# Performance work log

Measured on AMD Instinct MI355X. Metric: run time of the kernel, lower is better.

## Reference

```python
"""Hybrid bidirectional encoder trunk: DEPTH layers of parallel head groups (grouped-query attention with qk-RMSNorm and 2-D axial rotary | differential attention with partial rotary), dense SwiGLU FFN, adaLN shift/scale/gate conditioning, and a final conditioned RMSNorm.
The same parameter arrays are applied to two request groups.
Inputs: x_prompt (BATCH, SEQ, D_MODEL), x_sample (DEC_BATCH, DEC_SEQ, D_MODEL), c_prompt (BATCH, D_MODEL), c_sample (DEC_BATCH, D_MODEL); per-layer weights stacked on a leading DEPTH axis.
Outputs: (y_prompt (BATCH, SEQ, D_MODEL), y_sample (DEC_BATCH, DEC_SEQ, D_MODEL)).
"""
import math
import jax, jax.numpy as jnp
from jax import lax

D_MODEL = 1024
BATCH = 2
SEQ = 16384
DEPTH = 2
DEC_BATCH = 1
DEC_SEQ = 16384

HEAD_DIM = 64
A_HEADS = 8
A_KV_HEADS = 2
A_GROUP = A_HEADS // A_KV_HEADS
B_HEADS = 4
B_V_DIM = 2 * HEAD_DIM
A_WIDTH = A_HEADS * HEAD_DIM
B_WIDTH = B_HEADS * B_V_DIM
MIX_WIDTH = A_WIDTH + B_WIDTH
A_Q = A_HEADS * HEAD_DIM
A_KV = A_KV_HEADS * HEAD_DIM
B_QK = B_HEADS * 2 * HEAD_DIM
B_V = B_HEADS * B_V_DIM
IN_WIDTH = A_Q + 2 * A_KV + 2 * B_QK + B_V
SPLIT_POINTS = (A_Q, A_Q + A_KV, A_Q + 2 * A_KV, A_Q + 2 * A_KV + B_QK, A_Q + 2 * A_KV + 2 * B_QK)
D_FF = -(-8 * D_MODEL // (3 * 256)) * 256
GRID_W = 64
AXIAL_THETA = 10000.0
ROPE_THETA = 500000.0
PARTIAL_ROT = HEAD_DIM // 4
Q_BLOCK = 128
NORM_EPS = 1e-6


def rms_norm(x, g):
    xf = x.astype(jnp.float32)
    y = xf * lax.rsqrt(jnp.mean(xf * xf, axis=-1, keepdims=True) + NORM_EPS)
    return (y * g.astype(jnp.float32)).astype(x.dtype)


def rope_tables(pos, dim, theta):
    inv = 1.0 / (theta ** (jnp.arange(0, dim, 2, dtype=jnp.float32) / dim))
    ang = pos.astype(jnp.float32)[:, None] * inv[None, :]
    return (jnp.cos(ang), jnp.sin(ang))


def rotate(x, cos, sin):
    half = x.shape[-1] // 2
    xf = x.astype(jnp.float32)
    x1, x2 = xf[..., :half], xf[..., half:]
    c = cos[:, None, :]
    s = sin[:, None, :]
    return jnp.concatenate([x1 * c - x2 * s, x1 * s + x2 * c], axis=-1).astype(x.dtype)


def axial_rope(x, tabs):
    cos_r, sin_r, cos_c, sin_c = tabs
    half = HEAD_DIM // 2
    return jnp.concatenate([rotate(x[..., :half], cos_r, sin_r), rotate(x[..., half:], cos_c, sin_c)], axis=-1)


def partial_rope(x, cos, sin):
    return jnp.concatenate([rotate(x[..., :PARTIAL_ROT], cos, sin), x[..., PARTIAL_ROT:]], axis=-1)


def sweep_query_blocks(fn, qs):
    b, s = qs[0].shape[:2]
    nb = s // Q_BLOCK
    blocks = tuple(jnp.moveaxis(q.reshape((b, nb, Q_BLOCK) + q.shape[2:]), 1, 0) for q in qs)
    out = lax.map(fn, blocks)
    out = jnp.moveaxis(out, 0, 1)
    return out.reshape((b, s) + out.shape[3:])


def gqa_attention(q, k, v):
    scale = HEAD_DIM ** -0.5

    def block(qs):
        (qb,) = qs
        sc = jnp.einsum("bqkgd,bskd->bkgqs", qb, k).astype(jnp.float32) * scale
        p = jax.nn.softmax(sc, axis=-1).astype(v.dtype)
        return jnp.einsum("bkgqs,bskd->bqkgd", p, v)

    return sweep_query_blocks(block, (q,))


def diff_attention(q1, q2, k1, k2, v, lam):
    scale = HEAD_DIM ** -0.5

    def block(qs):
        q1b, q2b = qs
        s1 = jnp.einsum("bqhd,bshd->bhqs", q1b, k1).astype(jnp.float32) * scale
        s2 = jnp.einsum("bqhd,bshd->bhqs", q2b, k2).astype(jnp.float32) * scale
        p = (jax.nn.softmax(s1, axis=-1) - lam * jax.nn.softmax(s2, axis=-1)).astype(v.dtype)
        return jnp.einsum("bhqs,bshe->bqhe", p, v)

    return sweep_query_blocks(block, (q1, q2))


def encoder_layer(x, c_act, tabs_axial, tabs_partial, layer_idx, w_ada, b_ada, g_mix, w_in, g_q_a, g_k_a,
                  lam_q1, lam_k1, lam_q2, lam_k2, g_subln, w_out, g_ffn, w_gate_up, w_down):
    b, s, _ = x.shape
    mod = (c_act @ w_ada + b_ada)[:, None, :]
    sh1, sc1, gt1, sh2, sc2, gt2 = jnp.split(mod, 6, axis=-1)

    h = rms_norm(x, g_mix) * (1.0 + sc1) + sh1
    proj = h @ w_in
    qa, ka, va, qb, kb, vb = jnp.split(proj, SPLIT_POINTS, axis=-1)

    qa = axial_rope(rms_norm(qa.reshape(b, s, A_HEADS, HEAD_DIM), g_q_a), tabs_axial)
    qa = qa.reshape(b, s, A_KV_HEADS, A_GROUP, HEAD_DIM)
    ka = axial_rope(rms_norm(ka.reshape(b, s, A_KV_HEADS, HEAD_DIM), g_k_a), tabs_axial)
    va = va.reshape(b, s, A_KV_HEADS, HEAD_DIM)
    o_a = gqa_attention(qa, ka, va).reshape(b, s, A_WIDTH)

    cos_p, sin_p = tabs_partial
    qb = partial_rope(qb.reshape(b, s, B_HEADS * 2, HEAD_DIM), cos_p, sin_p).reshape(b, s, B_HEADS, 2, HEAD_DIM)
    kb = partial_rope(kb.reshape(b, s, B_HEADS * 2, HEAD_DIM), cos_p, sin_p).reshape(b, s, B_HEADS, 2, HEAD_DIM)
    vb = vb.reshape(b, s, B_HEADS, B_V_DIM)
    lam_init = 0.8 - 0.6 * math.exp(-0.3 * layer_idx)
    lam = (jnp.exp(jnp.sum(lam_q1.astype(jnp.float32) * lam_k1.astype(jnp.float32)))
           - jnp.exp(jnp.sum(lam_q2.astype(jnp.float32) * lam_k2.astype(jnp.float32))) + lam_init)
    o_b = diff_attention(qb[..., 0, :], qb[..., 1, :], kb[..., 0, :], kb[..., 1, :], vb, lam)
    o_b = (rms_norm(o_b, g_subln) * (1.0 - lam_init)).reshape(b, s, B_WIDTH)

    mixed = jnp.concatenate([o_a, o_b], axis=-1) @ w_out
    x = x + gt1 * mixed

    h = rms_norm(x, g_ffn) * (1.0 + sc2) + sh2
    gate, up = jnp.split(h @ w_gate_up, 2, axis=-1)
    x = x + gt2 * ((jax.nn.silu(gate) * up) @ w_down)
    return x


def run_trunk(x, c, w_ada, b_ada, g_mix, w_in, g_q_a, g_k_a, lam_q1, lam_k1, lam_q2, lam_k2, g_subln,
              w_out, g_ffn, w_gate_up, w_down, w_ada_final, b_ada_final, g_final):
    n = x.shape[1]
    rows = n // GRID_W
    row_idx = jnp.repeat(jnp.arange(rows), GRID_W)
    col_idx = jnp.tile(jnp.arange(GRID_W), rows)
    tabs_axial = rope_tables(row_idx, HEAD_DIM // 2, AXIAL_THETA) + rope_tables(col_idx, HEAD_DIM // 2, AXIAL_THETA)
    tabs_partial = rope_tables(jnp.arange(n), PARTIAL_ROT, ROPE_THETA)
    c_act = jax.nn.silu(c)
    for l in range(DEPTH):
        x = encoder_layer(x, c_act, tabs_axial, tabs_partial, l, w_ada[l], b_ada[l], g_mix[l], w_in[l],
                          g_q_a[l], g_k_a[l], lam_q1[l], lam_k1[l], lam_q2[l], lam_k2[l], g_subln[l],
                          w_out[l], g_ffn[l], w_gate_up[l], w_down[l])
    mod = (c_act @ w_ada_final + b_ada_final)[:, None, :]
    shift, scale = jnp.split(mod, 2, axis=-1)
    return rms_norm(x, g_final) * (1.0 + scale) + shift


def setup_inputs(seed: int = 0) -> dict:
    key = jax.random.key(seed)
    ks = jax.random.split(key, 24)
    f32 = jnp.float32
    nrm = lambda k, shape, s: jax.random.normal(k, shape, f32) * s
    return {
        "x_prompt": nrm(ks[0], (BATCH, SEQ, D_MODEL), 1.0),
        "x_sample": nrm(ks[1], (DEC_BATCH, DEC_SEQ, D_MODEL), 1.0),
        "c_prompt": nrm(ks[2], (BATCH, D_MODEL), 1.0),
        "c_sample": nrm(ks[3], (DEC_BATCH, D_MODEL), 1.0),
        "w_ada": nrm(ks[4], (DEPTH, D_MODEL, 6 * D_MODEL), 0.5 * D_MODEL ** -0.5),
        "b_ada": nrm(ks[5], (DEPTH, 6 * D_MODEL), 0.02),
        "g_mix": 1.0 + nrm(ks[6], (DEPTH, D_MODEL), 0.05),
        "w_in": nrm(ks[7], (DEPTH, D_MODEL, IN_WIDTH), D_MODEL ** -0.5),
        "g_q_a": 1.0 + nrm(ks[8], (DEPTH, HEAD_DIM), 0.05),
        "g_k_a": 1.0 + nrm(ks[9], (DEPTH, HEAD_DIM), 0.05),
        "lam_q1": nrm(ks[10], (DEPTH, HEAD_DIM), 0.1),
        "lam_k1": nrm(ks[11], (DEPTH, HEAD_DIM), 0.1),
        "lam_q2": nrm(ks[12], (DEPTH, HEAD_DIM), 0.1),
        "lam_k2": nrm(ks[13], (DEPTH, HEAD_DIM), 0.1),
        "g_subln": 1.0 + nrm(ks[14], (DEPTH, B_V_DIM), 0.05),
        "w_out": nrm(ks[15], (DEPTH, MIX_WIDTH, D_MODEL), MIX_WIDTH ** -0.5),
        "g_ffn": 1.0 + nrm(ks[16], (DEPTH, D_MODEL), 0.05),
        "w_gate_up": nrm(ks[17], (DEPTH, D_MODEL, 2 * D_FF), D_MODEL ** -0.5),
        "w_down": nrm(ks[18], (DEPTH, D_FF, D_MODEL), D_FF ** -0.5),
        "w_ada_final": nrm(ks[19], (D_MODEL, 2 * D_MODEL), 0.5 * D_MODEL ** -0.5),
        "b_ada_final": nrm(ks[20], (2 * D_MODEL,), 0.02),
        "g_final": 1.0 + nrm(ks[21], (D_MODEL,), 0.05),
    }


def reference(x_prompt, x_sample, c_prompt, c_sample, w_ada, b_ada, g_mix, w_in, g_q_a, g_k_a,
              lam_q1, lam_k1, lam_q2, lam_k2, g_subln, w_out, g_ffn, w_gate_up, w_down,
              w_ada_final, b_ada_final, g_final):
    y_prompt = run_trunk(x_prompt, c_prompt, w_ada, b_ada, g_mix, w_in, g_q_a, g_k_a, lam_q1, lam_k1,
                         lam_q2, lam_k2, g_subln, w_out, g_ffn, w_gate_up, w_down,
                         w_ada_final, b_ada_final, g_final)
    y_sample = run_trunk(x_sample, c_sample, w_ada, b_ada, g_mix, w_in, g_q_a, g_k_a, lam_q1, lam_k1,
                         lam_q2, lam_k2, g_subln, w_out, g_ffn, w_gate_up, w_down,
                         w_ada_final, b_ada_final, g_final)
    return (y_prompt, y_sample)
```

## Files before the change

### kernel.hip

```cpp
#include <hip/hip_runtime.h>
#include <hip/hip_cooperative_groups.h>
#include <cstdio>
#include <cstdint>
#include <cmath>
namespace cg = cooperative_groups;
namespace pg8 {
#define PG8_LAS __attribute__((address_space(3)))
typedef unsigned short bf16_t;
typedef short bf16x8 __attribute__((ext_vector_type(8)));
typedef float f32x4 __attribute__((ext_vector_type(4)));
typedef unsigned u32x4 __attribute__((ext_vector_type(4)));
constexpr int BM = 256, BK = 64, HALF = 128, HTB = HALF * BK * 2  , STAGE_BYTES = 8 * HTB, NXCD = 8, WGM = 8;

__host__ __device__ __forceinline__ int lds_byte(int r, int c) { const int st = (r >> 4) * 2 + (c >> 5), rr = r & 15, cc = c & 31, ob = rr * 64 + cc * 2; return st * 1024 + (ob ^ (((ob >> 9) & 1) << 5)); }
__host__ __device__ __forceinline__ void stage_rc(int b, int& R, int& C) { const int st = b / 1024, sb = b % 1024, swz = sb ^ (((sb >> 9) & 1) << 5); R = (st >> 1) * 16 + swz / 64; C = (st & 1) * 32 + (swz % 64) / 2; }
__host__ __device__ __forceinline__ int perm32(int rho) { const int n = rho >> 4, i = rho & 15; return 8 * (i >> 2) + 4 * n + (i & 3); }

struct Unit { int pm, pn; };
struct Gemm { const bf16_t* A; const bf16_t* Bt; int M, N, K; };

struct StaticOrder {
    int nM, nN, nwg, G, c;
    __host__ __device__ void init(int M, int N, int G_, int c_) { nM = M / BM; nN = N / BM; nwg = nM * nN; G = G_; c = c_; }
    __host__ __device__ bool next(int i, Unit& u) const {
// ... 499 lines not shown
  #define VSL(t) ((((t))&3)*VSLOTB)
  #define DMA_V(t,slot) do{ glds16(vsrc+(long)(t)*KVBLK*PQ,(unsigned)__builtin_amdgcn_readfirstlane(vdst+(slot))); glds16(vsrc+(long)(t)*KVBLK*PQ+64,(unsigned)__builtin_amdgcn_readfirstlane(vdst+(slot)+8192)); }while(0)
  const int vb0=(int)(lds0+LDS_V)+((lane>>4)&1)*32+(lane&3)*8+(4*hi+((lane&15)>>2))*64;
  const char*Kbase=shm+LDS_K; bf16x8 kf[8];
  const lds_cptr shm3=(lds_cptr)shm; const lds_cptr kp0=shm3+LDS_K+hi*1024+r32*16; const lds_cptr vp0=shm3+LDS_V+((lane>>4)&1)*32+(lane&3)*8+(4*hi+((lane&15)>>2))*64;
  constexpr int NT=SEQ/KVBLK;
  DMA_K(0,0);DMA_V(0,VSL(0));DMA_K(1,SLOTB);DMA_V(1,VSL(1));
  bf16x8 qr[4];
  #pragma unroll
  for(int d0=0;d0<4;++d0)qr[d0]=*reinterpret_cast<const bf16x8*>(&Qw[(long)r32*PQ+d0*16+hi*8]);
  float mhat=0.f,l_reg=0.f;f32x16 o[4];o[0]=f32x16{};o[1]=f32x16{};o[2]=f32x16{};o[3]=f32x16{};f32x16 negm=f32x16{};asm volatile("":"+v"(negm));
  #define CMASK(P0,P1,t) do{}while(0)
  bool resc=false;
  #define START(P0,P1) do{ const float rm=rowmax(P0,P1); resc=false; \
    { const float dl=rm; mhat=fadd_s(mhat,dl); \
      _Pragma("unroll") for(int r=0;r<16;++r){P0[r]=fsub_s(P0[r],dl);P1[r]=fsub_s(P1[r],dl);} \
      _Pragma("unroll") for(int r=0;r<16;++r)negm[r]=-mhat; asm volatile("":"+v"(negm)); } \
    _Pragma("unroll") for(int r=0;r<16;++r)P0[r]=__builtin_amdgcn_exp2f(P0[r]); }while(0)
  #define RESC() do{ if(resc){ asm volatile("s_waitcnt lgkmcnt(0)":::"memory"); \
      _Pragma("unroll") for(int d_=0;d_<4;++d_) _Pragma("unroll") for(int r=0;r<16;++r)o[d_][r]*=wsf[crow(r,hi)]; } }while(0)
  f32x16 pA0,pA1,pB0,pB1;
  int sl_prev=0,sl_cur=0,sl_next=SLOTB;
  #define ROT() do{sl_prev=sl_cur;sl_cur=sl_next;sl_next=(sl_next==(NSLOT-1)*SLOTB)?0:sl_next+SLOTB;}while(0)
  DMA_K(2,2*SLOTB);
  WAIT_BAR(3);
  qkt(pA0,pA1,Kbase,qr,negm,r32,hi);asm volatile("s_nop 15\n\ts_nop 7":"+v"(pA0),"+v"(pA1));CMASK(pA0,pA1,0);
  START(pA0,pA1);
  _Pragma("unroll") for(int r=0;r<16;++r)pA1[r]=__builtin_amdgcn_exp2f(pA1[r]);
  WAIT_BAR(0);
  DMA_K(3,0);DMA_V(2,VSL(2));
  ROT();
  kload8(kf,kp0+sl_cur);
  WAIT_BAR(3);
  s16x4 vlo[8],vhi[8]; u32x4 pw0,pw1,pw2,pw3;
  #define PKW(P,B) cvtpk_s(P[B],P[B+1])
  #define PAF(k) __builtin_bit_cast(bf16x8,pw##k)
  #define VFR(i) (bf16x8){vlo[i][0],vlo[i][1],vlo[i][2],vlo[i][3],vhi[i][0],vhi[i][1],vhi[i][2],vhi[i][3]}
  #define PIN(x) asm volatile("":"+v"(x))
  #define MX3(a,b,c) __builtin_fmaxf(__builtin_fmaxf((a),(b)),(c))
  #define GAPA(MF,A0,A1,A2,A3,W0,W1,PW) do{ MF; sacc+=A0; sacc+=A1; sacc+=A2; sacc+=A3; PIN(sacc); W0; W1; PIN(PW); SBAR(); }while(0)
  #define EX(v) __builtin_amdgcn_exp2f(v)
  #define GAPB(MF,X,B) do{ MF; X[B]=EX(X[B]); X[B+1]=EX(X[B+1]); PIN(X); SBAR(); }while(0)
  #define VRD2(i) do{ vlo[i]=vtr(vp_+(8192+((i)>>2)*4096+((i)&3)*1024)); vhi[i]=vtr(vp_+(8192+((i)>>2)*4096+((i)&3)*1024+512)); SBAR(); }while(0)
  #define VRD(i) do{ vlo[i]=vtr(vp_+(((i)>>2)*4096+((i)&3)*1024)); vhi[i]=vtr(vp_+(((i)>>2)*4096+((i)&3)*1024+512)); }while(0)
  #define KRD(G,j) do{ if(G){ kload2(kf,kp0+sl_next,j); SBAR(); } }while(0)
  #define STEP(C0,C1,P0,P1,t,GK,GV,GL) do{ SBAR(); \
    const lds_cptr vp_=vp0+VSL((t)-1); \
    VRD(0); SBAR(); float sacc=(P0[0]+P0[1]); \
    GAPA(C0=__builtin_amdgcn_mfma_f32_32x32x16_bf16(kf[0],qr[0],negm,0,0,0), P0[2],P0[3],P0[4],P0[5],     pw0[0]=PKW(P0,0), pw0[1]=PKW(P0,2), pw0); \
    VRD(4); SBAR(); GAPA(C1=__builtin_amdgcn_mfma_f32_32x32x16_bf16(kf[1],qr[0],negm,0,0,0), P0[6],P0[7],P0[8],P0[9],     pw0[2]=PKW(P0,4), pw0[3]=PKW(P0,6), pw0); \
    VRD(1); SBAR(); GAPA(C0=__builtin_amdgcn_mfma_f32_32x32x16_bf16(kf[2],qr[1],C0,0,0,0),   P0[10],P0[11],P0[12],P0[13], pw1[0]=PKW(P0,8), pw1[1]=PKW(P0,10), pw1); \
    VRD(5); SBAR(); GAPA(C1=__builtin_amdgcn_mfma_f32_32x32x16_bf16(kf[3],qr[1],C1,0,0,0),   P0[14],P0[15],P1[0],P1[1],   pw1[2]=PKW(P0,12),pw1[3]=PKW(P0,14), pw1); \
    VRD(2); SBAR(); GAPA(C0=__builtin_amdgcn_mfma_f32_32x32x16_bf16(kf[4],qr[2],C0,0,0,0),   P1[2],P1[3],P1[4],P1[5],     pw2[0]=PKW(P1,0), pw2[1]=PKW(P1,2), pw2); \
    VRD(6); SBAR(); GAPA(C1=__builtin_amdgcn_mfma_f32_32x32x16_bf16(kf[5],qr[2],C1,0,0,0),   P1[6],P1[7],P1[8],P1[9],     pw2[2]=PKW(P1,4), pw2[3]=PKW(P1,6), pw2); \
    VRD(3); SBAR(); GAPA(C0=__builtin_amdgcn_mfma_f32_32x32x16_bf16(kf[6],qr[3],C0,0,0,0),   P1[10],P1[11],P1[12],P1[13], pw3[0]=PKW(P1,8), pw3[1]=PKW(P1,10), pw3); \
    VRD(7); SBAR(); GAPA(C1=__builtin_amdgcn_mfma_f32_32x32x16_bf16(kf[7],qr[3],C1,0,0,0),   P1[14],P1[15],0.f,0.f,       pw3[2]=PKW(P1,12),pw3[3]=PKW(P1,14), pw3); \
    l_reg+=sacc; \
    if(GK){DMA_K((t)+3,sl_cur);} if(GV){DMA_V((t)+2,VSL((t)+2));} \
    CMASK(C0,C1,t); \
    if constexpr(!FIXED){ float a=MX3(C0[0],C0[1],C1[0]),b=MX3(C0[2],C0[3],C1[1]); a=MX3(a,C1[2],C1[3]); \
      _Pragma("unroll") for(int r=4;r<16;r+=4){a=MX3(a,C0[r],C0[r+1]);b=MX3(b,C0[r+2],C0[r+3]);a=MX3(a,C1[r],C1[r+1]);b=MX3(b,C1[r+2],C1[r+3]);} \
      float rm=__builtin_fmaxf(a,b); { auto rr=__builtin_amdgcn_permlane32_swap(__float_as_uint(rm),__float_as_uint(rm),false,false); rm=__builtin_fmaxf(__uint_as_float(rr[0]),__uint_as_float(rr[1])); } \
      resc=false; \
      if(__builtin_expect(__any(rm>(float)THRL),0)){ const float dl=__builtin_fmaxf(rm,0.f); mhat+=dl; \
        _Pragma("unroll") for(int r=0;r<16;++r){C0[r]-=dl;C1[r]-=dl;} \
        _Pragma("unroll") for(int r=0;r<16;++r)negm[r]=-mhat; asm volatile("":"+v"(negm)); \
        const float f=__builtin_amdgcn_exp2f(-dl); l_reg*=f; if(hi==0)wsf[r32]=f; resc=true; } } \
    SBAR(); \
    GAPB(o[0]=__builtin_amdgcn_mfma_f32_32x32x16_bf16(PAF(0),VFR(0),o[0],0,0,0), C0,0); VRD2(0); \
    GAPB(o[1]=__builtin_amdgcn_mfma_f32_32x32x16_bf16(PAF(0),VFR(4),o[1],0,0,0), C0,2); VRD2(4); \
    GAPB(o[0]=__builtin_amdgcn_mfma_f32_32x32x16_bf16(PAF(1),VFR(1),o[0],0,0,0), C0,4); VRD2(1); \
    GAPB(o[1]=__builtin_amdgcn_mfma_f32_32x32x16_bf16(PAF(1),VFR(5),o[1],0,0,0), C0,6); VRD2(5); \
    GAPB(o[0]=__builtin_amdgcn_mfma_f32_32x32x16_bf16(PAF(2),VFR(2),o[0],0,0,0), C0,8); VRD2(2); \
    GAPB(o[1]=__builtin_amdgcn_mfma_f32_32x32x16_bf16(PAF(2),VFR(6),o[1],0,0,0), C0,10); VRD2(6); \
    GAPB(o[0]=__builtin_amdgcn_mfma_f32_32x32x16_bf16(PAF(3),VFR(3),o[0],0,0,0), C0,12); VRD2(3); \
    GAPB(o[1]=__builtin_amdgcn_mfma_f32_32x32x16_bf16(PAF(3),VFR(7),o[1],0,0,0), C0,14); VRD2(7); \
    GAPB(o[2]=__builtin_amdgcn_mfma_f32_32x32x16_bf16(PAF(0),VFR(0),o[2],0,0,0), C1,0); \
    GAPB(o[3]=__builtin_amdgcn_mfma_f32_32x32x16_bf16(PAF(0),VFR(4),o[3],0,0,0), C1,2); \
    KRD(GL,0); GAPB(o[2]=__builtin_amdgcn_mfma_f32_32x32x16_bf16(PAF(1),VFR(1),o[2],0,0,0), C1,4); \
    KRD(GL,1); GAPB(o[3]=__builtin_amdgcn_mfma_f32_32x32x16_bf16(PAF(1),VFR(5),o[3],0,0,0), C1,6); \
    KRD(GL,2); GAPB(o[2]=__builtin_amdgcn_mfma_f32_32x32x16_bf16(PAF(2),VFR(2),o[2],0,0,0), C1,8); \
    KRD(GL,3); GAPB(o[3]=__builtin_amdgcn_mfma_f32_32x32x16_bf16(PAF(2),VFR(6),o[3],0,0,0), C1,10); \
    GAPB(o[2]=__builtin_amdgcn_mfma_f32_32x32x16_bf16(PAF(3),VFR(3),o[2],0,0,0), C1,12); \
    GAPB(o[3]=__builtin_amdgcn_mfma_f32_32x32x16_bf16(PAF(3),VFR(7),o[3],0,0,0), C1,14); \
    }while(0)
  int t=1;
  #undef CMASK
  #define CMASK(P0,P1,t) do{}while(0)
  for(;t+5<NT;t+=2){
    STEP(pB0,pB1,pA0,pA1,t,true,true,true);     WAIT_BAR(5); RESC(); ROT();
    STEP(pA0,pA1,pB0,pB1,t+1,true,true,true);   WAIT_BAR(5); RESC(); ROT();
  }
  #undef CMASK
  #define CMASK(P0,P1,t) do{}while(0)
  #define ENDW(tt) do{ if((tt)+3<NT){WAIT_BAR(5);} else if((tt)+2<NT){WAIT_BAR(4);} else {WAIT_BAR(0);} }while(0)
  for(;t+1<NT;t+=2){
    STEP(pB0,pB1,pA0,pA1,t,(t+3<NT),(t+2<NT),(t+1<NT));       ENDW(t);   RESC(); ROT();
    STEP(pA0,pA1,pB0,pB1,t+1,(t+4<NT),(t+3<NT),(t+2<NT));     ENDW(t+1); RESC(); ROT();
  }
  STEP(pB0,pB1,pA0,pA1,NT-1,false,false,false); RESC();
  { float sacc=pB0[0]+pB0[1]; _Pragma("unroll") for(int r=2;r<16;++r)sacc+=pB0[r]; _Pragma("unroll") for(int r=0;r<16;++r)sacc+=pB1[r]; l_reg+=sacc;
    pw0=(u32x4){PKW(pB0,0),PKW(pB0,2),PKW(pB0,4),PKW(pB0,6)};pw1=(u32x4){PKW(pB0,8),PKW(pB0,10),PKW(pB0,12),PKW(pB0,14)};pw2=(u32x4){PKW(pB1,0),PKW(pB1,2),PKW(pB1,4),PKW(pB1,6)};pw3=(u32x4){PKW(pB1,8),PKW(pB1,10),PKW(pB1,12),PKW(pB1,14)};
    SBAR(); pv(o,vb0+VSL(NT-1),PAF(0),PAF(1),PAF(2),PAF(3)); }
  asm volatile("s_waitcnt lgkmcnt(0)\n\ts_barrier":::"memory");
  #undef PKW
  #undef PAF
  #undef VFR
  #undef PIN
  #undef MX3
  #undef GAPA
  #undef GAPB
  #undef EX
  #undef VRD
  #undef VRD2
  #undef KRD
  #undef STEP
  #undef ENDW
  {auto rr=__builtin_amdgcn_permlane32_swap(__float_as_uint(l_reg),__float_as_uint(l_reg),false,false);l_reg=__uint_as_float(rr[0])+__uint_as_float(rr[1]);}
  if(hi==0)wsf[32+r32]=l_reg;asm volatile("s_waitcnt lgkmcnt(0)":::"memory");
  float rli[16];
  #pragma unroll
  for(int r=0;r<16;++r)rli[r]=__builtin_amdgcn_rcpf(wsf[32+crow(r,hi)]);
  bf16*Ow=Op+(long)(q0+wid*QBLK)*PO;
  { bf16*stg=(bf16*)(shm+LDS_OST)+wid*4096;
    #pragma unroll
    for(int r=0;r<16;++r){const int orow=crow(r,hi);
      #pragma unroll
      for(int d0=0;d0<4;++d0)stg[orow*128+d0*32+r32]=__float2bfloat16(o[d0][r]*rli[r]);}
    asm volatile("s_waitcnt lgkmcnt(0)":::"memory");
    #pragma unroll
    for(int i=0;i<8;++i){const int row=i*4+(lane>>4),ch=lane&15; const u32x4 v=*(const u32x4*)(stg+row*128+ch*8); ATTN_STORE16(Ow+(long)row*PO+ch*8,v);} }
  asm volatile("s_waitcnt lgkmcnt(0)\n\ts_barrier":::"memory");
  #undef DMA_K
  #undef DMA_V
  #undef VSL
  #undef CMASK
  #undef START
  #undef RESC
  #undef ROT
}
constexpr int ATTN_LDS_BYTES=LDS_BYTES;
#undef SBAR
#undef WAIT_BAR
}
constexpr int DM = 1024, SEQL = 16384, NSEQ = 3, MROWS = NSEQ * SEQL;
constexpr int DEPTH = 2, INW = 2304, DFF = 2816, GU = 2 * DFF, ADA = 6 * DM;
constexpr float NORM_EPS = 1e-6f;
constexpr size_t MiB = 1u << 20;
constexpr size_t WS_TAB = 0;
constexpr size_t WS_TP = WS_TAB, WS_TR = WS_TAB + 1 * MiB, WS_TC = WS_TR + 32768;
constexpr size_t WS_MOD = 2 * MiB;
constexpr size_t WS_MODF = WS_MOD + (size_t)DEPTH * 3 * ADA * 4;
constexpr size_t WS_GUARD = 3 * MiB;
constexpr size_t WS_W = 4 * MiB;
constexpr size_t W_IN_E = (size_t)INW * DM, W_OUT_E = (size_t)DM * DM, W_GU_E = (size_t)GU * DM, W_DN_E = (size_t)DM * DFF;
constexpr size_t W_LAYER_E = W_IN_E + W_OUT_E + W_GU_E + W_DN_E;
constexpr size_t WS_XN = 52 * MiB;
constexpr size_t WS_PROJ = 148 * MiB;
constexpr size_t WS_MIX = 364 * MiB;
constexpr size_t WS_HID = WS_PROJ;
constexpr size_t WS_END = 460 * MiB;
static_assert(WS_W + DEPTH * W_LAYER_E * 2 <= WS_XN, "weights fit");
static_assert(WS_HID + (size_t)MROWS * DFF * 2 <= WS_END, "hid fits");
constexpr int LDS_BYTES = 147456;

#define GAS __attribute__((address_space(1)))
#define LAS __attribute__((address_space(3)))
typedef unsigned short bf16;
typedef unsigned v4u __attribute__((ext_vector_type(4)));
typedef unsigned v2u __attribute__((ext_vector_type(2)));
typedef float f32x4 __attribute__((ext_vector_type(4)));
typedef float f32x2 __attribute__((ext_vector_type(2)));
#define LDS_WAIT() asm volatile("s_waitcnt lgkmcnt(0)" ::: "memory")
__device__ __forceinline__ unsigned f2bf(float f) { unsigned u = __builtin_bit_cast(unsigned, f); return (u + 0x7fffu + ((u >> 16) & 1u)) >> 16; }
__device__ __forceinline__ unsigned pk2(float lo, float hi) { return f2bf(lo) | (f2bf(hi) << 16); }
__device__ __forceinline__ float bf2f(unsigned short b) { return __builtin_bit_cast(float, (unsigned)b << 16); }
__device__ __forceinline__ float shx(float v, int lane, int o) { return __builtin_bit_cast(float, __builtin_amdgcn_ds_bpermute((lane ^ o) << 2, __builtin_bit_cast(int, v))); }
__device__ __forceinline__ float wave_sum(float v, int lane) {
#pragma unroll
    for (int o = 1; o < 64; o <<= 1) v += shx(v, lane, o);
    return v;
}
__device__ __forceinline__ float silu_f(float x) { return x / (1.0f + __expf(-x)); }

struct Args {
    const float* in[22]; float* out; unsigned char* ws;
    float invA[16]; float invP[8]; float lam_init[2]; int pad[2];
};
struct Frame { LAS unsigned char* lds; int tid, lane, wave, G, gw, NGW; };

__device__ __forceinline__ const float* xrow(const float* p0, const float* p1, int r) { return r < 2 * SEQL ? p0 + (size_t)r * DM : p1 + (size_t)(r - 2 * SEQL) * DM; }

__device__ __forceinline__ void p0_transpose_item(const float* W, int K, int N, bf16* WT, int k0, int n0, int drow0, LAS float* scr, int lane) {
#pragma unroll 8
    for (int i = 0; i < 32; ++i) { const int kk = 2 * i + (lane >> 5); scr[kk * 33 + (lane & 31)] = W[(size_t)(k0 + kk) * N + n0 + (lane & 31)]; }
    LDS_WAIT(); asm volatile("" ::: "memory");
    const int c = lane & 7;
#pragma unroll
    for (int j = 0; j < 4; ++j) { const int n = (lane >> 3) + 8 * j; const LAS float* s = scr + (8 * c) * 33 + n;
        v4u o; o.x = pk2(s[0 * 33], s[1 * 33]); o.y = pk2(s[2 * 33], s[3 * 33]); o.z = pk2(s[4 * 33], s[5 * 33]); o.w = pk2(s[6 * 33], s[7 * 33]);
        *(GAS v4u*)(WT + (size_t)(drow0 + n) * K + k0 + 8 * c) = o; }
    LDS_WAIT(); asm volatile("" ::: "memory");
}
__device__ __forceinline__ void p0_prologue(const Frame& F, const Args& a) {
    unsigned char* ws = a.ws;
    {
        LAS float* red = (LAS float*)(F.lds + 131072);
        const float* cp = a.in[2]; const float* cs = a.in[3];
        for (int it = blockIdx.x; it < 224; it += F.G) {
            const float* W; const float* bias; float* dst; int N, n0;
            if (it < 192) { const int l = it / 96; n0 = (it % 96) * 64; N = ADA; W = a.in[4] + (size_t)l * DM * ADA; bias = a.in[5] + l * ADA; dst = (float*)(ws + WS_MOD) + (size_t)l * 3 * ADA; }
            else { n0 = (it - 192) * 64; N = 2 * DM; W = a.in[19]; bias = a.in[20]; dst = (float*)(ws + WS_MODF); }
            float a0 = 0.f, a1 = 0.f, a2 = 0.f;
            const int kb = F.wave * 128;
#pragma unroll 8
            for (int kk = 0; kk < 128; ++kk) { const int k = kb + kk; const float wv = W[(size_t)k * N + n0 + F.lane];
                a0 += silu_f(cp[k]) * wv; a1 += silu_f(cp[DM + k]) * wv; a2 += silu_f(cs[k]) * wv; }
            red[(F.wave * 3 + 0) * 64 + F.lane] = a0; red[(F.wave * 3 + 1) * 64 + F.lane] = a1; red[(F.wave * 3 + 2) * 64 + F.lane] = a2;
            __syncthreads();
            if (F.tid < 192) { const int b = F.tid >> 6, ln = F.tid & 63; float s = bias[n0 + ln];
#pragma unroll
                for (int w = 0; w < 8; ++w) s += red[(w * 3 + b) * 64 + ln];
                dst[(size_t)b * N + n0 + ln] = s; }
            __syncthreads();
        }
    }
    {
        const int gt = blockIdx.x * 512 + F.tid, NT = F.G * 512;
        if (gt < 2 * DEPTH) ((unsigned*)(ws + WS_GUARD))[gt] = 0u;
        f32x2* TP = (f32x2*)(ws + WS_TP); f32x2* TR = (f32x2*)(ws + WS_TR); f32x2* TC = (f32x2*)(ws + WS_TC);
        for (int e = gt; e < SEQL * 8 + 256 * 16 + 64 * 16; e += NT) {
            float ang; f32x2* dst;
            if (e < SEQL * 8) { ang = (float)(e >> 3) * a.invP[e & 7]; dst = TP + e; }
            else if (e < SEQL * 8 + 4096) { const int q = e - SEQL * 8; ang = (float)(q >> 4) * a.invA[q & 15]; dst = TR + q; }
            else { const int q = e - SEQL * 8 - 4096; ang = (float)(q >> 4) * a.invA[q & 15]; dst = TC + q; }
            double rev = (double)ang * 0.15915494309189535; rev -= __builtin_rint(rev);
            const float fr = (float)rev;
            *dst = (f32x2){__builtin_amdgcn_cosf(fr), __builtin_amdgcn_sinf(fr)};
        }
    }
    {
        LAS float* scr = (LAS float*)(F.lds + F.wave * 16384);
        constexpr int I_IN = (DM / 64) * (INW / 32), I_OUT = (DM / 64) * (DM / 32), I_GU = (DM / 64) * (GU / 32), I_DN = (DFF / 64) * (DM / 32);
        constexpr int I_L = I_IN + I_OUT + I_GU + I_DN;
        for (int it = F.gw; it < DEPTH * I_L; it += F.NGW) {
            const int l = it / I_L; int r = it % I_L;
            bf16* wl = (bf16*)(ws + WS_W) + (size_t)l * W_LAYER_E;
            if (r < I_IN) { const int nblk = INW / 32, kb = r / nblk, nb = r % nblk; p0_transpose_item(a.in[7] + (size_t)l * DM * INW, DM, INW, wl, 64 * kb, 32 * nb, 32 * nb, scr, F.lane); continue; } r -= I_IN;
            if (r < I_OUT) { const int nblk = DM / 32, kb = r / nblk, nb = r % nblk; p0_transpose_item(a.in[15] + (size_t)l * DM * DM, DM, DM, wl + W_IN_E, 64 * kb, 32 * nb, 32 * nb, scr, F.lane); continue; } r -= I_OUT;
            if (r < I_GU) { const int nblk = GU / 32, kb = r / nblk, nb = r % nblk; const int n0 = 32 * nb; const int half = n0 >= DFF ? 1 : 0, j = n0 - half * DFF;
                p0_transpose_item(a.in[17] + (size_t)l * DM * GU, DM, GU, wl + W_IN_E + W_OUT_E, 64 * kb, n0, 256 * (j >> 7) + 128 * half + (j & 127), scr, F.lane); continue; } r -= I_GU;
            { const int nblk = DM / 32, kb = r / nblk, nb = r % nblk; p0_transpose_item(a.in[18] + (size_t)l * DFF * DM, DFF, DM, wl + W_IN_E + W_OUT_E + W_GU_E, 64 * kb, 32 * nb, 32 * nb, scr, F.lane); }
        }
    }
}

__device__ __forceinline__ void e_norm_mod(const Frame& F, const float* x0, const float* x1, const float* g, const float* modl, int off_sh, int off_sc, bf16* XN) {
    for (int m = F.gw; m < MROWS; m += F.NGW) {
        const f32x4* xr = (const f32x4*)xrow(x0, x1, m) + F.lane; const int b = m >> 14;
        f32x4 v[4]; float s2 = 0.f;
#pragma unroll
        for (int j = 0; j < 4; ++j) { v[j] = xr[64 * j]; s2 += (v[j].x * v[j].x + v[j].y * v[j].y) + (v[j].z * v[j].z + v[j].w * v[j].w); }
        const float rstd = __builtin_amdgcn_rsqf(wave_sum(s2, F.lane) * (1.f / DM) + NORM_EPS);
        const f32x4* gp = (const f32x4*)g + F.lane; const f32x4* scp = (const f32x4*)(modl + b * ADA + off_sc) + F.lane; const f32x4* shp = (const f32x4*)(modl + b * ADA + off_sh) + F.lane;
        unsigned long long* o8 = (unsigned long long*)(XN + (size_t)m * DM) + F.lane;
#pragma unroll
        for (int j = 0; j < 4; ++j) { const f32x4 o = v[j] * rstd * gp[64 * j] * (1.0f + scp[64 * j]) + shp[64 * j];
            o8[64 * j] = (unsigned long long)pk2(o.x, o.y) | ((unsigned long long)pk2(o.z, o.w) << 32); }
    }
}
__device__ __forceinline__ void e_final(const Frame& F, float* out, const float* g, const float* modf) {
    for (int m = F.gw; m < MROWS; m += F.NGW) {
        f32x4* xr = (f32x4*)(out + (size_t)m * DM) + F.lane; const int b = m >> 14;
        f32x4 v[4]; float s2 = 0.f;
#pragma unroll
        for (int j = 0; j < 4; ++j) { v[j] = xr[64 * j]; s2 += (v[j].x * v[j].x + v[j].y * v[j].y) + (v[j].z * v[j].z + v[j].w * v[j].w); }
        const float rstd = __builtin_amdgcn_rsqf(wave_sum(s2, F.lane) * (1.f / DM) + NORM_EPS);
        const f32x4* gp = (const f32x4*)g + F.lane; const f32x4* shp = (const f32x4*)(modf + b * 2 * DM) + F.lane; const f32x4* scp = (const f32x4*)(modf + b * 2 * DM + DM) + F.lane;
#pragma unroll
        for (int j = 0; j < 4; ++j) xr[64 * j] = v[j] * rstd * gp[64 * j] * (1.0f + scp[64 * j]) + shp[64 * j];
    }
}
__device__ __forceinline__ float sq8(v4u w) { float s = 0.f;
#pragma unroll
    for (int i = 0; i < 4; ++i) { const float lo = __builtin_bit_cast(float, w[i] << 16), hi = __builtin_bit_cast(float, w[i] & 0xffff0000u); s += lo * lo + hi * hi; }
    return s; }
__device__ __forceinline__ void e_qk_fix(const Frame& F, bf16* PROJ, const float* gq, const float* gk, const f32x2* TP, const f32x2* TR, const f32x2* TC, float C2, unsigned* guard) {
    float mq2 = 0.f, mk2 = 0.f;
    const int d = F.lane, i = d & 15;
    const float g_q = gq[d], g_k = gk[d];
    for (int m = F.gw; m < MROWS; m += F.NGW) {
        bf16* pr = PROJ + (size_t)m * INW; const int t = m & (SEQL - 1);
        const f32x2 cs = (d < 32) ? TR[(t >> 6) * 16 + i] : TC[(t & 63) * 16 + i];
        float v[10];
#pragma unroll
        for (int hh = 0; hh < 10; ++hh) v[hh] = bf2f(pr[hh * 64 + d]);
        { float sq = sq8(*((const v4u*)(pr + 768) + d)), sk = sq8(*((const v4u*)(pr + 1280) + d));
          sq += shx(sq, d, 1); sk += shx(sk, d, 1); sq += shx(sq, d, 2); sk += shx(sk, d, 2); sq += shx(sq, d, 4); sk += shx(sk, d, 4);
          mq2 = fmaxf(mq2, sq); mk2 = fmaxf(mk2, sk); }
        float w[4]; int col[4];
#pragma unroll
        for (int it = 0; it < 4; ++it) { const int sub = it * 4 + (d >> 4); col[it] = (sub < 8 ? 768 + sub * 64 : 1280 + (sub - 8) * 64) + i; w[it] = bf2f(pr[col[it]]); }
        const f32x2 cp = TP[t * 8 + (d & 7)];
#pragma unroll
        for (int hh = 0; hh < 10; ++hh) {
            const float ss = wave_sum(v[hh] * v[hh], d);
            const float y = v[hh] * __builtin_amdgcn_rsqf(ss * (1.f / 64.f) + NORM_EPS) * (hh < 8 ? g_q : g_k);
            const float p = shx(y, d, 16);
            float o = (d & 16) ? (p * cs.y + y * cs.x) : (y * cs.x - p * cs.y);
            if (hh < 8) o *= C2;
            pr[hh * 64 + d] = (bf16)f2bf(o);
        }
#pragma unroll
        for (int it = 0; it < 4; ++it) {
            const float y = w[it], p = shx(y, d, 8);
            const float o = (d & 8) ? (p * cp.y + y * cp.x) : (y * cp.x - p * cp.y);
            pr[col[it]] = (bf16)f2bf(o);
        }
    }
#pragma unroll
    for (int o = 1; o < 64; o <<= 1) { mq2 = fmaxf(mq2, shx(mq2, d, o)); mk2 = fmaxf(mk2, shx(mk2, d, o)); }
    LAS float* red = (LAS float*)(F.lds);
    __syncthreads();
    if (F.lane == 0) { red[F.wave * 2] = mq2; red[F.wave * 2 + 1] = mk2; }
    __syncthreads();
    if (F.tid < 2) { float m = 0.f;
#pragma unroll
        for (int w = 0; w < 8; ++w) m = fmaxf(m, red[w * 2 + F.tid]);
        atomicMax(guard + F.tid, __builtin_bit_cast(unsigned, m)); }
    __syncthreads();
}
__device__ __forceinline__ void e_diff_combine(const Frame& F, bf16* MIX, const bf16* O2, const float* lq1, const float* lk1, const float* lq2, const float* lk2, const float* gsub, float lam_init) {
    const float lam = __expf(wave_sum(lq1[F.lane] * lk1[F.lane], F.lane)) - __expf(wave_sum(lq2[F.lane] * lk2[F.lane], F.lane)) + lam_init;
    const float g0 = gsub[2 * F.lane] * (1.0f - lam_init), g1 = gsub[2 * F.lane + 1] * (1.0f - lam_init);
    for (int m = F.gw; m < MROWS; m += F.NGW) {
        unsigned* p1 = (unsigned*)(MIX + (size_t)m * DM + 512) + F.lane; const unsigned* p2 = (const unsigned*)(O2 + (size_t)m * 512) + F.lane;
        unsigned a[4], b[4];
#pragma unroll
        for (int h = 0; h < 4; ++h) { a[h] = p1[64 * h]; b[h] = p2[64 * h]; }
#pragma unroll
        for (int h = 0; h < 4; ++h) {
            const float d0 = bf2f((unsigned short)(a[h] & 0xffffu)) - lam * bf2f((unsigned short)(b[h] & 0xffffu));
            const float d1 = bf2f((unsigned short)(a[h] >> 16)) - lam * bf2f((unsigned short)(b[h] >> 16));
            const float rn = __builtin_amdgcn_rsqf(wave_sum(d0 * d0 + d1 * d1, F.lane) * (1.f / 128.f) + NORM_EPS);
            p1[64 * h] = pk2(d0 * rn * g0, d1 * rn * g1);
        }
    }
}
constexpr float ATT_C2 = 0.125f * 1.4426950408889634f;
constexpr int ATT_UNITS = NSEQ * 8 * 64;
template <bool FA, bool FB> __device__ __forceinline__ void attn_phase_all(const Frame& F, char* lds, const bf16* PROJ, bf16* MIX, bf16* O2) {
    const int G = F.G, bx = blockIdx.x;
    const bool xs = (G % 8 == 0) && (ATT_UNITS % 8 == 0);
    const int cx = xs ? G / 8 : G, per = xs ? ATT_UNITS / 8 : ATT_UNITS, ubase = xs ? (bx % 8) * per : 0, j = xs ? bx / 8 : bx;
    for (int q = j; q < per; q += cx) {
        const int u = ubase + q; const int qb = u & 63, bh = u >> 6, b = bh >> 3, hd = bh & 7;
        const attn_body::bf16* P = (const attn_body::bf16*)PROJ + (size_t)b * SEQL * INW;
        attn_body::attn_unit<8, FA>(qb, P + 64 * hd, P + 512 + 64 * (hd >> 2), P + 640 + 64 * (hd >> 2), (attn_body::bf16*)(MIX + (size_t)b * SEQL * DM + 64 * hd), DM, lds);
    }
    for (int q = j; q < per; q += cx) {
        const int u = ubase + q; const int qb = u & 63, bh = u >> 6, b = bh >> 3, e = bh & 7, h = e >> 1, s = e & 1;
        const attn_bfat::bf16* P = (const attn_bfat::bf16*)PROJ + (size_t)b * SEQL * INW;
        bf16* Ob = s == 0 ? MIX + (size_t)b * SEQL * DM + 512 + 128 * h : O2 + (size_t)b * SEQL * 512 + 128 * h;
        attn_bfat::attn_unit<8, FB>(qb, P + 768 + 128 * h + 64 * s, P + 1280 + 128 * h + 64 * s, P + 1792 + 128 * h, (attn_bfat::bf16*)Ob, s == 0 ? DM : 512, lds);
    }
}

__global__ void __launch_bounds__(512, 2) mk_fwd(Args args) {
    extern __shared__ __attribute__((aligned(16))) unsigned char lds[];
    cg::grid_group grid = cg::this_grid();
    Frame F;
    F.lds = (LAS unsigned char*)lds; F.tid = threadIdx.x; F.lane = F.tid & 63; F.wave = __builtin_amdgcn_readfirstlane(F.tid >> 6);
    F.G = gridDim.x; F.gw = blockIdx.x * 8 + F.wave; F.NGW = F.G * 8;
    unsigned char* ws = args.ws;
    const float* xp = args.in[0]; const float* xsm = args.in[1]; float* out = args.out;
    bf16* XN = (bf16*)(ws + WS_XN); bf16* O2 = (bf16*)(ws + WS_XN); bf16* PROJ = (bf16*)(ws + WS_PROJ); bf16* MIX = (bf16*)(ws + WS_MIX); bf16* HID = (bf16*)(ws + WS_HID);
    const float* MOD = (const float*)(ws + WS_MOD); const float* MODF = (const float*)(ws + WS_MODF);
    const f32x2* TP = (const f32x2*)(ws + WS_TP); const f32x2* TR = (const f32x2*)(ws + WS_TR); const f32x2* TC = (const f32x2*)(ws + WS_TC);

#define REFRESH() do { int t_ = threadIdx.x; asm volatile("" : "+v"(t_)); F.tid = t_; F.lane = t_ & 63; F.wave = __builtin_amdgcn_readfirstlane(t_ >> 6); F.gw = blockIdx.x * 8 + F.wave; } while (0)
    p0_prologue(F, args);
    grid.sync();
#pragma unroll 1
    for (int l = 0; l < DEPTH; ++l) {
        const float* x0 = l == 0 ? xp : out; const float* x1 = l == 0 ? xsm : out + (size_t)2 * SEQL * DM;
        const float* modl = MOD + (size_t)l * 3 * ADA;
        const bf16* wl = (const bf16*)(ws + WS_W) + (size_t)l * W_LAYER_E;
        REFRESH(); e_norm_mod(F, x0, x1, args.in[6] + l * DM, modl, 0, DM, XN);
        grid.sync();
        { pg8::Gemm g{XN, wl, MROWS, INW, DM}; pg8::StaticOrder S; S.init(MROWS, INW, F.G, (int)blockIdx.x);
          pg8::EpiProj E{PROJ, INW, 3, 5, ATT_C2};
          pg8::gemm_phase<pg8::EpiProj, pg8::StaticOrder, true, true>(F.lds, g, S, E); }
        grid.sync();
        REFRESH(); e_qk_fix(F, PROJ, args.in[8] + l * 64, args.in[9] + l * 64, TP, TR, TC, ATT_C2, (unsigned*)(ws + WS_GUARD) + 2 * l);
        grid.sync();
        {
          int t_ = threadIdx.x; asm volatile("" : "+v"(t_));
          float ga = fabsf(args.in[8][l * 64 + (t_ & 63)]), gb = fabsf(args.in[9][l * 64 + (t_ & 63)]);
#pragma unroll
          for (int o = 1; o < 64; o <<= 1) { ga = fmaxf(ga, shx(ga, t_ & 63, o)); gb = fmaxf(gb, shx(gb, t_ & 63, o)); }
          const bool fa = __builtin_amdgcn_readfirstlane((int)(64.5f * ga * gb * ATT_C2 <= 48.f)) != 0;
          const unsigned* gw_ = (const unsigned*)(ws + WS_GUARD) + 2 * l;
          const float q2 = __builtin_bit_cast(float, __hip_atomic_load(gw_, __ATOMIC_RELAXED, __HIP_MEMORY_SCOPE_AGENT)), k2 = __builtin_bit_cast(float, __hip_atomic_load(gw_ + 1, __ATOMIC_RELAXED, __HIP_MEMORY_SCOPE_AGENT));
          const bool fb = __builtin_amdgcn_readfirstlane((int)(q2 * k2 <= 48.f * 48.f)) != 0;
          if (fa && fb) attn_phase_all<true, true>(F, (char*)lds, PROJ, MIX, O2);
          else if (fa) attn_phase_all<true, false>(F, (char*)lds, PROJ, MIX, O2);
          else if (fb) attn_phase_all<false, true>(F, (char*)lds, PROJ, MIX, O2);
          else attn_phase_all<false, false>(F, (char*)lds, PROJ, MIX, O2); }
        grid.sync();
        REFRESH(); e_diff_combine(F, MIX, O2, args.in[10] + l * 64, args.in[11] + l * 64, args.in[12] + l * 64, args.in[13] + l * 64, args.in[14] + l * 128, args.lam_init[l]);
        grid.sync();
        { pg8::Gemm g{MIX, wl + W_IN_E, MROWS, DM, DM}; pg8::StaticOrder S; S.init(MROWS, DM, F.G, (int)blockIdx.x);
          pg8::EpiResGate E{x0, x1, out, modl + 2 * DM, ADA};
          pg8::gemm_phase<pg8::EpiResGate, pg8::StaticOrder, true, true>(F.lds, g, S, E); }
        grid.sync();
        REFRESH(); e_norm_mod(F, out, out + (size_t)2 * SEQL * DM, args.in[16] + l * DM, modl, 3 * DM, 4 * DM, XN);
        grid.sync();
        { pg8::Gemm g{XN, wl + W_IN_E + W_OUT_E, MROWS, GU, DM}; pg8::StaticOrder S; S.init(MROWS, GU, F.G, (int)blockIdx.x);
          pg8::EpiSwiGLU E{HID, DFF};
          pg8::gemm_phase<pg8::EpiSwiGLU, pg8::StaticOrder, true, true>(F.lds, g, S, E); }
        grid.sync();
        { pg8::Gemm g{HID, wl + W_IN_E + W_OUT_E + W_GU_E, MROWS, DM, DFF}; pg8::StaticOrder S; S.init(MROWS, DM, F.G, (int)blockIdx.x);
          pg8::EpiResGate E{out, out + (size_t)2 * SEQL * DM, out, modl + 5 * DM, ADA};
          pg8::gemm_phase<pg8::EpiResGate, pg8::StaticOrder, true, true>(F.lds, g, S, E); }
        grid.sync();
    }
    REFRESH(); e_final(F, out, args.in[21], MODF);
}

extern "C" void kernel_launch(void* const* d_in, const int* in_sizes, int n_in, void* d_out, int out_size, void* d_ws, size_t ws_size, hipStream_t stream) {
    static int grid = 0;
    if (grid == 0) {
        if (n_in != 22 || out_size != MROWS * DM || ws_size < WS_END) { fprintf(stderr, "kernel_launch: unexpected shapes (n_in %d, out %d, ws %zu)\n", n_in, out_size, ws_size); grid = -1; return; }
        int dev = 0, cus = 0, per_cu = 0;
        if (hipGetDevice(&dev) != hipSuccess || hipDeviceGetAttribute(&cus, hipDeviceAttributeMultiprocessorCount, dev) != hipSuccess) { grid = -1; return; }
        if (hipFuncSetAttribute((const void*)mk_fwd, hipFuncAttributeMaxDynamicSharedMemorySize, LDS_BYTES) != hipSuccess) { fprintf(stderr, "kernel_launch: hipFuncSetAttribute failed\n"); grid = -1; return; }
        if (hipOccupancyMaxActiveBlocksPerMultiprocessor(&per_cu, (const void*)mk_fwd, 512, LDS_BYTES) != hipSuccess || per_cu < 1) { fprintf(stderr, "kernel_launch: occupancy query says %d\n", per_cu); per_cu = 1; }
        (void)hipGetLastError();
        grid = cus * per_cu;
    }
    if (grid < 0) return;
    Args a{};
    for (int i = 0; i < 22; ++i) a.in[i] = (const float*)d_in[i];
    a.out = (float*)d_out; a.ws = (unsigned char*)d_ws;
    for (int i = 0; i < 16; ++i) a.invA[i] = 1.0f / powf(10000.0f, (float)(2 * i) / 32.0f);
    for (int i = 0; i < 8; ++i) a.invP[i] = 1.0f / powf(500000.0f, (float)(2 * i) / 16.0f);
    for (int l = 0; l < 2; ++l) a.lam_init[l] = (float)(0.8 - 0.6 * exp(-0.3 * (double)l));
    void* kargs[] = {&a};
    hipError_t e = hipLaunchCooperativeKernel((const void*)mk_fwd, dim3(grid), dim3(512), kargs, LDS_BYTES, stream);
    if (e != hipSuccess) fprintf(stderr, "kernel_launch: cooperative launch failed: %s (grid %d)\n", hipGetErrorString(e), grid);
}
```

Baseline: 11.15 ms.

## Replace cooperative grid.sync with hierarchical per-XCD atomic barrier

Swaps the cooperative-groups grid.sync between fused phases for a custom two-level barrier. Blocks first arrive on a per-XCD counter, then one leader per XCD arrives on a top-level counter, and release is broadcast through generation words. The goal is to cut the cost of the roughly 18 grid-wide barriers by keeping most atomic traffic inside each XCD. In exchange it adds a workspace region that must be zeroed with a memset on every launch, spin-timeout fallbacks that could let blocks pass the barrier too early, and more complex memory-ordering reasoning.

```diff
diff --git a/kernel.hip b/kernel.hip
--- a/kernel.hip
+++ b/kernel.hip
@@ -675,6 +675,7 @@
 constexpr size_t WS_MOD = 2 * MiB;
 constexpr size_t WS_MODF = WS_MOD + (size_t)DEPTH * 3 * ADA * 4;
 constexpr size_t WS_GUARD = 3 * MiB;
+constexpr size_t WS_BAR = 3 * MiB + 65536;
 constexpr size_t WS_W = 4 * MiB;
 constexpr size_t W_IN_E = (size_t)INW * DM, W_OUT_E = (size_t)DM * DM, W_GU_E = (size_t)GU * DM, W_DN_E = (size_t)DM * DFF;
 constexpr size_t W_LAYER_E = W_IN_E + W_OUT_E + W_GU_E + W_DN_E;
@@ -870,6 +871,74 @@
         }
     }
 }
+#define RLX_AGENT __ATOMIC_RELAXED, __HIP_MEMORY_SCOPE_AGENT
+#define XB_TMO      128
+#define XB_XCNT(j)  (256  + 64 * (j))
+#define XB_XSUB(j)  (1280 + 64 * (j))
+#define XB_XGEN(j)  (2304 + 64 * (j))
+#define XB_TOP      3328
+#define XB_TOPGEN   3392
+#define XCD_BAR_WORDS 3456
+#define XB_SPIN_CAP (1u << 18)
+
+__device__ __forceinline__ unsigned xb_ld(unsigned* p)              { return __hip_atomic_load(p, __ATOMIC_RELAXED, __HIP_MEMORY_SCOPE_AGENT); }
+__device__ __forceinline__ unsigned xb_add(unsigned* p, unsigned v) { return __hip_atomic_fetch_add(p, v, __ATOMIC_RELAXED, __HIP_MEMORY_SCOPE_AGENT); }
+__device__ __forceinline__ unsigned xb_xcc_id() { return (unsigned)__builtin_amdgcn_s_getreg((3 << 11) | 20) & 0xFu; }
+#define XB_SPIN(cond, bar) do { unsigned _sp = 0; while (cond) { __builtin_amdgcn_s_sleep(1); \
+    if ((++_sp & 255u) == 0u) { if (xb_ld(&(bar)[XB_TMO])) break; if (_sp > XB_SPIN_CAP) { atomicAdd(&(bar)[XB_TMO], 1u); break; } } } } while (0)
+
+struct XcdBarrier {
+    unsigned* bar; unsigned x;
+    volatile LAS unsigned* st;
+};
+
+__device__ __forceinline__ XcdBarrier xcd_barrier_post(unsigned* bar, volatile LAS unsigned* st) {
+    XcdBarrier b; b.bar = bar; b.x = xb_xcc_id(); b.st = st;
+    if (threadIdx.x == 0) (void)xb_add(&bar[XB_XCNT(b.x)], 1u);
+    return b;
+}
+__device__ __forceinline__ void xcd_barrier_complete(unsigned* bar, unsigned x, unsigned& nloc, unsigned& nx) {
+    const unsigned G = gridDim.x * gridDim.y * gridDim.z;
+    unsigned sum, cnt, mine, sp = 0u;
+    for (;;) {
+        sum = 0u; cnt = 0u; mine = 0u;
+#pragma unroll
+        for (unsigned j = 0; j < 16; ++j) { const unsigned c = xb_ld(&bar[XB_XCNT(j)]); sum += c; cnt += (c > 0u) ? 1u : 0u; mine = (j == x) ? c : mine; }
+        if (sum == G) break;
+        __builtin_amdgcn_s_sleep(1);
+        if ((++sp & 255u) == 0u) { if (xb_ld(&bar[XB_TMO])) break; if (sp > XB_SPIN_CAP) { atomicAdd(&bar[XB_TMO], 1u); break; } }
+    }
+    nloc = mine > 0u ? mine : 1u; nx = cnt > 0u ? cnt : 1u;
+}
+
+__device__ __forceinline__ void xcd_barrier(const XcdBarrier& b) {
+    asm volatile("s_waitcnt vmcnt(0)" ::: "memory");
+    __syncthreads();
+    if (threadIdx.x == 0) {
+        unsigned* bar = b.bar;
+        __builtin_amdgcn_s_waitcnt(0);
+        unsigned nloc = b.st[0], nx = b.st[1];
+        if (nloc == 0u) { xcd_barrier_complete(bar, b.x, nloc, nx); b.st[0] = nloc; b.st[1] = nx; }
+        const unsigned old = xb_add(&bar[XB_XSUB(b.x)], 1u);
+        const unsigned gen = old / nloc;
+        if (old + 1u == (gen + 1u) * nloc) {
+            __builtin_amdgcn_fence(__ATOMIC_RELEASE, "agent");
+            asm volatile("s_waitcnt vmcnt(0)" ::: "memory");
+            const unsigned og = xb_add(&bar[XB_TOP], 1u);
+            const unsigned tg = og / nx;
+            if (og + 1u == (tg + 1u) * nx) xb_add(&bar[XB_TOPGEN], 1u);
+            else XB_SPIN(xb_ld(&bar[XB_TOPGEN]) == tg, bar);
+            __builtin_amdgcn_fence(__ATOMIC_ACQUIRE, "agent");
+            xb_add(&bar[XB_XGEN(b.x)], 1u);
+            asm volatile("s_waitcnt vmcnt(0)" ::: "memory");
+        } else {
+            XB_SPIN(xb_ld(&bar[XB_XGEN(b.x)]) == gen, bar);
+            __builtin_amdgcn_fence(__ATOMIC_ACQUIRE, "agent");
+            asm volatile("s_waitcnt vmcnt(0)" ::: "memory");
+        }
+    }
+    __syncthreads();
+}
 constexpr float ATT_C2 = 0.125f * 1.4426950408889634f;
 constexpr int ATT_UNITS = NSEQ * 8 * 64;
 template <bool FA, bool FB> __device__ __forceinline__ void attn_phase_all(const Frame& F, char* lds, const bf16* PROJ, bf16* MIX, bf16* O2) {
@@ -892,6 +961,11 @@
 __global__ void __launch_bounds__(512, 2) mk_fwd(Args args) {
     extern __shared__ __attribute__((aligned(16))) unsigned char lds[];
     cg::grid_group grid = cg::this_grid();
+    volatile LAS unsigned* bst = (volatile LAS unsigned*)((LAS unsigned char*)lds + (LDS_BYTES - 64));
+    if (threadIdx.x < 2) bst[threadIdx.x] = 0u;
+    __syncthreads();
+    const XcdBarrier xbar = xcd_barrier_post((unsigned*)(args.ws + WS_BAR), bst);
+#define GSYNC() xcd_barrier(xbar)
     Frame F;
     F.lds = (LAS unsigned char*)lds; F.tid = threadIdx.x; F.lane = F.tid & 63; F.wave = __builtin_amdgcn_readfirstlane(F.tid >> 6);
     F.G = gridDim.x; F.gw = blockIdx.x * 8 + F.wave; F.NGW = F.G * 8;
@@ -910,13 +984,13 @@
         const float* modl = MOD + (size_t)l * 3 * ADA;
         const bf16* wl = (const bf16*)(ws + WS_W) + (size_t)l * W_LAYER_E;
         REFRESH(); e_norm_mod(F, x0, x1, args.in[6] + l * DM, modl, 0, DM, XN);
-        grid.sync();
+        GSYNC();
         { pg8::Gemm g{XN, wl, MROWS, INW, DM}; pg8::StaticOrder S; S.init(MROWS, INW, F.G, (int)blockIdx.x);
           pg8::EpiProj E{PROJ, INW, 3, 5, ATT_C2};
           pg8::gemm_phase<pg8::EpiProj, pg8::StaticOrder, true, true>(F.lds, g, S, E); }
-        grid.sync();
+        GSYNC();
         REFRESH(); e_qk_fix(F, PROJ, args.in[8] + l * 64, args.in[9] + l * 64, TP, TR, TC, ATT_C2, (unsigned*)(ws + WS_GUARD) + 2 * l);
-        grid.sync();
+        GSYNC();
         {
           int t_ = threadIdx.x; asm volatile("" : "+v"(t_));
           float ga = fabsf(args.in[8][l * 64 + (t_ & 63)]), gb = fabsf(args.in[9][l * 64 + (t_ & 63)]);
@@ -930,23 +1004,23 @@
           else if (fa) attn_phase_all<true, false>(F, (char*)lds, PROJ, MIX, O2);
           else if (fb) attn_phase_all<false, true>(F, (char*)lds, PROJ, MIX, O2);
           else attn_phase_all<false, false>(F, (char*)lds, PROJ, MIX, O2); }
-        grid.sync();
+        GSYNC();
         REFRESH(); e_diff_combine(F, MIX, O2, args.in[10] + l * 64, args.in[11] + l * 64, args.in[12] + l * 64, args.in[13] + l * 64, args.in[14] + l * 128, args.lam_init[l]);
-        grid.sync();
+        GSYNC();
         { pg8::Gemm g{MIX, wl + W_IN_E, MROWS, DM, DM}; pg8::StaticOrder S; S.init(MROWS, DM, F.G, (int)blockIdx.x);
           pg8::EpiResGate E{x0, x1, out, modl + 2 * DM, ADA};
           pg8::gemm_phase<pg8::EpiResGate, pg8::StaticOrder, true, true>(F.lds, g, S, E); }
-        grid.sync();
+        GSYNC();
         REFRESH(); e_norm_mod(F, out, out + (size_t)2 * SEQL * DM, args.in[16] + l * DM, modl, 3 * DM, 4 * DM, XN);
-        grid.sync();
+        GSYNC();
         { pg8::Gemm g{XN, wl + W_IN_E + W_OUT_E, MROWS, GU, DM}; pg8::StaticOrder S; S.init(MROWS, GU, F.G, (int)blockIdx.x);
           pg8::EpiSwiGLU E{HID, DFF};
           pg8::gemm_phase<pg8::EpiSwiGLU, pg8::StaticOrder, true, true>(F.lds, g, S, E); }
-        grid.sync();
+        GSYNC();
         { pg8::Gemm g{HID, wl + W_IN_E + W_OUT_E + W_GU_E, MROWS, DM, DFF}; pg8::StaticOrder S; S.init(MROWS, DM, F.G, (int)blockIdx.x);
           pg8::EpiResGate E{out, out + (size_t)2 * SEQL * DM, out, modl + 5 * DM, ADA};
           pg8::gemm_phase<pg8::EpiResGate, pg8::StaticOrder, true, true>(F.lds, g, S, E); }
-        grid.sync();
+        GSYNC();
     }
     REFRESH(); e_final(F, out, args.in[21], MODF);
 }
@@ -963,6 +1037,7 @@
         grid = cus * per_cu;
     }
     if (grid < 0) return;
+    if (hipMemsetAsync((char*)d_ws + WS_BAR, 0, 16384, stream) != hipSuccess) { fprintf(stderr, "kernel_launch: memset failed\n"); return; }
     Args a{};
     for (int i = 0; i < 22; ++i) a.in[i] = (const float*)d_in[i];
     a.out = (float*)d_out; a.ws = (unsigned char*)d_ws;
```

Measured after the change: 10.90 ms. 1.02x faster.
